# Kernel optimization log

Measured on AMD Instinct MI355X. Metric: run time of the kernel, lower is better.

Reference implementation:

```python
"""Hybrid streaming-encoder trunk with parallel head groups (Hymba-style integration).

Each layer has two sub-layers, both modulated by a per-sequence conditioning vector c
through adaLN shift / scale / gate, with RMSNorm pre-normalisation and plain residual adds:
  1. token mixing: ONE combined input projection whose columns are partitioned among
     (a) an RG-LRU head group (Griffin recurrent block: causal width-4 depthwise conv ->
         real-gated linear recurrence with block-diagonal gates, times a GeLU gate branch), and
     (b) a multi-scale causal pooling head group (PoolFormer: trailing-window means over
         2/4/8/16 frames minus the token, per-group linear map, per-channel scale);
     the group outputs are concatenated and passed through ONE output projection.
  2. channel mixing: dense SwiGLU FFN.
A final RMSNorm closes the trunk. All mixers are strictly causal (a subset of chunk-causal).

Inputs:  x (BATCH, SEQ, D_MODEL) float32, c (BATCH, D_MODEL) float32, per-layer weights.
Output:  (BATCH, SEQ, D_MODEL).
"""
import jax, jax.numpy as jnp
from jax import lax

D_MODEL = 2048
BATCH = 2
SEQ = 16384
DEPTH = 1


D_MIX = D_MODEL
D_LRU = D_MIX // 2
D_POOL = D_MIX - D_LRU
LRU_HEADS = 16
LRU_HEAD_DIM = D_LRU // LRU_HEADS
CONV_WIDTH = 4
LRU_C = 8.0
POOL_WINDOWS = (2, 4, 8, 16)
POOL_GROUPS = len(POOL_WINDOWS)
POOL_GROUP_DIM = D_POOL // POOL_GROUPS
D_FF = ((8 * D_MODEL + 3 * 256 - 1) // (3 * 256)) * 256
N_MOD = 6
EPS = 1e-6


def rmsnorm(x, g):
    xf = x.astype(jnp.float32)
    y = xf * lax.rsqrt(jnp.mean(xf * xf, axis=-1, keepdims=True) + EPS)
    return (y * g.astype(jnp.float32)).astype(x.dtype)


def modulate(h, shift, scale):
    return h * (1 + scale[:, None, :]) + shift[:, None, :]


def causal_dwconv(x, w, b):
    y = lax.conv_general_dilated(
        x, w[:, None, :].astype(x.dtype), window_strides=(1,),
        padding=[(CONV_WIDTH - 1, 0)],
        dimension_numbers=("NWC", "WIO", "NWC"),
        feature_group_count=x.shape[-1])
    return y + b.astype(x.dtype)


def rg_lru(x, w_a, b_a, w_i, b_i, lam):
    bsz, seq, _ = x.shape
    xf = x.astype(jnp.float32)
    xh = xf.reshape(bsz, seq, LRU_HEADS, LRU_HEAD_DIM)
    r = jax.nn.sigmoid(jnp.einsum("bshi,hij->bshj", xh, w_a.astype(jnp.float32)).reshape(bsz, seq, D_LRU)
                       + b_a.astype(jnp.float32))
    i = jax.nn.sigmoid(jnp.einsum("bshi,hij->bshj", xh, w_i.astype(jnp.float32)).reshape(bsz, seq, D_LRU)
                       + b_i.astype(jnp.float32))
    log_a = LRU_C * r * jax.nn.log_sigmoid(lam.astype(jnp.float32))
    a = jnp.exp(log_a)
    mult = jnp.sqrt(-jnp.expm1(2.0 * log_a))
    u = mult * (i * xf)

    def combine(left, right):
        a1, b1 = left
        a2, b2 = right
        return a1 * a2, a2 * b1 + b2

    _, h = lax.associative_scan(combine, (a, u), axis=1)
    return h


def pool_mixer(x, w_pool, ls_pool):
    bsz, seq, _ = x.shape
    xf = x.astype(jnp.float32)
    cs0 = jnp.concatenate([jnp.zeros((bsz, 1, D_POOL), jnp.float32), jnp.cumsum(xf, axis=1)], axis=1)
    pos1 = jnp.arange(1, seq + 1, dtype=jnp.float32)
    outs = []
    for g, w in enumerate(POOL_WINDOWS):
        sl = slice(g * POOL_GROUP_DIM, (g + 1) * POOL_GROUP_DIM)
        c0 = cs0[..., sl]
        upper = c0[:, 1:]
        lower = jnp.concatenate([jnp.zeros((bsz, w - 1, POOL_GROUP_DIM), jnp.float32),
                                 c0[:, :seq - w + 1]], axis=1)
        count = jnp.minimum(pos1, float(w))[None, :, None]
        outs.append((upper - lower) / count - xf[..., sl])
    pooled = jnp.stack(outs, axis=2)
    y = jnp.einsum("bsgc,gcd->bsgd", pooled, w_pool.astype(jnp.float32)) * ls_pool.astype(jnp.float32)
    return y.reshape(bsz, seq, D_POOL)


def setup_inputs(seed: int = 0) -> dict:
    key = jax.random.key(seed)
    ks = jax.random.split(key, 24)
    f32 = jnp.float32
    nrm = lambda k, shape, s: jax.random.normal(k, shape, f32) * s
    a0 = jax.random.uniform(ks[12], (DEPTH, D_LRU), f32, 0.9, 0.999)
    s0 = a0 ** (1.0 / LRU_C)
    lam = jnp.log(s0) - jnp.log1p(-s0)
    return {
        "x": nrm(ks[0], (BATCH, SEQ, D_MODEL), 1.0),
        "c": nrm(ks[1], (BATCH, D_MODEL), 1.0),
        "w_ada": nrm(ks[2], (DEPTH, D_MODEL, N_MOD * D_MODEL), 0.5 * D_MODEL ** -0.5),
        "b_ada": nrm(ks[3], (DEPTH, N_MOD * D_MODEL), 0.02),
        "g_norm_mix": 1.0 + nrm(ks[4], (DEPTH, D_MODEL), 0.05),
        "w_in": nrm(ks[5], (DEPTH, D_MODEL, 2 * D_LRU + D_POOL), D_MODEL ** -0.5),
        "w_conv": nrm(ks[6], (DEPTH, CONV_WIDTH, D_LRU), CONV_WIDTH ** -0.5),
        "b_conv": nrm(ks[7], (DEPTH, D_LRU), 0.02),
        "w_rg_a": nrm(ks[8], (DEPTH, LRU_HEADS, LRU_HEAD_DIM, LRU_HEAD_DIM), LRU_HEAD_DIM ** -0.5),
        "b_rg_a": nrm(ks[9], (DEPTH, D_LRU), 0.02),
        "w_rg_i": nrm(ks[10], (DEPTH, LRU_HEADS, LRU_HEAD_DIM, LRU_HEAD_DIM), LRU_HEAD_DIM ** -0.5),
        "b_rg_i": nrm(ks[11], (DEPTH, D_LRU), 0.02),
        "lru_lambda": lam,
        "w_pool": nrm(ks[13], (DEPTH, POOL_GROUPS, POOL_GROUP_DIM, POOL_GROUP_DIM), POOL_GROUP_DIM ** -0.5),
        "ls_pool": 1.0 + nrm(ks[14], (DEPTH, POOL_GROUPS, POOL_GROUP_DIM), 0.1),
        "w_out": nrm(ks[15], (DEPTH, D_MIX, D_MODEL), D_MIX ** -0.5),
        "g_norm_ffn": 1.0 + nrm(ks[16], (DEPTH, D_MODEL), 0.05),
        "w_ffn_gate": nrm(ks[17], (DEPTH, D_MODEL, D_FF), D_MODEL ** -0.5),
        "w_ffn_up": nrm(ks[18], (DEPTH, D_MODEL, D_FF), D_MODEL ** -0.5),
        "w_ffn_down": nrm(ks[19], (DEPTH, D_FF, D_MODEL), D_FF ** -0.5),
        "g_norm_final": 1.0 + nrm(ks[20], (D_MODEL,), 0.05),
    }


def reference(x, c, w_ada, b_ada, g_norm_mix, w_in, w_conv, b_conv, w_rg_a, b_rg_a,
              w_rg_i, b_rg_i, lru_lambda, w_pool, ls_pool, w_out, g_norm_ffn,
              w_ffn_gate, w_ffn_up, w_ffn_down, g_norm_final):
    dt = x.dtype
    c_act = jax.nn.silu(c)
    for l in range(DEPTH):
        mod = c_act @ w_ada[l] + b_ada[l]
        sh1, sc1, gt1, sh2, sc2, gt2 = jnp.split(mod, N_MOD, axis=-1)

        h = modulate(rmsnorm(x, g_norm_mix[l]), sh1, sc1)
        proj = h @ w_in[l]
        xr = proj[..., :D_LRU]
        gr = proj[..., D_LRU:2 * D_LRU]
        xp = proj[..., 2 * D_LRU:]
        xr = causal_dwconv(xr, w_conv[l], b_conv[l])
        hr = rg_lru(xr, w_rg_a[l], b_rg_a[l], w_rg_i[l], b_rg_i[l], lru_lambda[l])
        y_lru = (hr * jax.nn.gelu(gr.astype(jnp.float32))).astype(dt)
        y_pool = pool_mixer(xp, w_pool[l], ls_pool[l]).astype(dt)
        y = jnp.concatenate([y_lru, y_pool], axis=-1) @ w_out[l]
        x = x + gt1[:, None, :] * y

        h = modulate(rmsnorm(x, g_norm_ffn[l]), sh2, sc2)
        f = (jax.nn.silu(h @ w_ffn_gate[l]) * (h @ w_ffn_up[l])) @ w_ffn_down[l]
        x = x + gt2[:, None, :] * f
    return rmsnorm(x, g_norm_final)
```

## Files before the change

### kernel.hip

```cpp
#include <hip/hip_runtime.h>
#include <hip/hip_cooperative_groups.h>
#include <cstdio>
#include <cstdint>
namespace cg = cooperative_groups;

#define LAS __attribute__((address_space(3)))
typedef unsigned short bf16_t;
typedef short bf16x8 __attribute__((ext_vector_type(8)));
typedef float f32x4 __attribute__((ext_vector_type(4)));
typedef unsigned u32x4 __attribute__((ext_vector_type(4)));
typedef unsigned u32x2 __attribute__((ext_vector_type(2)));

constexpr int Dm = 2048, NB = 2, SEQ = 16384, T = NB * SEQ, DLRU = 1024, NPROJ = 3072, DFF = 5632, NGU = 2 * DFF, NMOD = 6 * Dm;
constexpr int TC = 256, NCH = SEQ / TC;
constexpr int NTHREADS = 512, NWAVES = 8;
constexpr float EPS = 1e-6f;
constexpr float LOG2E = 1.4426950408889634f;

struct Params {
    const float *x, *c, *w_ada, *b_ada, *g_mix, *w_in, *w_conv, *b_conv, *w_rg_a, *b_rg_a, *w_rg_i, *b_rg_i, *lam, *w_pool, *ls_pool, *w_out, *g_ffn, *w_gate, *w_up, *w_down, *g_final;
    float* out;
    bf16_t *WinT, *WoutT, *WguT, *WdT, *WpT, *WAf;
    float *mod, *aggP, *aggE;
    bf16_t *HB, *proj, *pooled, *ycat, *act;
    float* x1;
};

__device__ __forceinline__ unsigned cvt_pk_bf16(float lo, float hi) { unsigned r; asm("v_cvt_pk_bf16_f32 %0, %1, %2" : "=v"(r) : "v"(lo), "v"(hi)); return r; }
__device__ __forceinline__ float bf_lo(unsigned w) { return __uint_as_float(w << 16); }
__device__ __forceinline__ float bf_hi(unsigned w) { return __uint_as_float(w & 0xffff0000u); }
__device__ __forceinline__ float fast_sigmoid(float v) { return __builtin_amdgcn_rcpf(1.0f + __builtin_amdgcn_exp2f(-LOG2E * v)); }
__device__ __forceinline__ float wave_sum(float v) {
#pragma unroll
    for (int o = 1; o < 64; o <<= 1) v += __shfl_xor(v, o);
    return v;
}

namespace pg8 {
constexpr int BM = 256, BK = 64, HALF = 128, HTB = HALF * BK * 2  , STAGE_BYTES = 8 * HTB, NXCD = 8, WGM = 8;

__host__ __device__ __forceinline__ int lds_byte(int r, int c) { const int st = (r >> 4) * 2 + (c >> 5), rr = r & 15, cc = c & 31, ob = rr * 64 + cc * 2; return st * 1024 + (ob ^ (((ob >> 9) & 1) << 5)); }
__host__ __device__ __forceinline__ void stage_rc(int b, int& R, int& C) { const int st = b / 1024, sb = b % 1024, swz = sb ^ (((sb >> 9) & 1) << 5); R = (st >> 1) * 16 + swz / 64; C = (st & 1) * 32 + (swz % 64) / 2; }
__host__ __device__ __forceinline__ int perm32(int rho) { const int n = rho >> 4, i = rho & 15; return 8 * (i >> 2) + 4 * n + (i & 3); }

struct Unit { int pm, pn; };
struct Gemm { const bf16_t* A; const bf16_t* Bt; int M, N, K, lda, ldb, a_pn_off; };

struct StaticOrder {
    int nM, nN, nwg, G, c;
    __host__ __device__ void init(int M, int N, int G_, int c_) { nM = M / BM; nN = N / BM; nwg = nM * nN; G = G_; c = c_; }
    __host__ __device__ bool next(int i, Unit& u) const {
        const long L = (long)i * G + c; if (L >= nwg) return false;
        int wgid = (int)L; { const int q = nwg / NXCD, r = nwg % NXCD, xcd = wgid % NXCD, off = wgid / NXCD; wgid = (xcd < r ? xcd * (q + 1) : r * (q + 1) + (xcd - r) * q) + off; }
        const int nig = WGM * nN, gid = wgid / nig, fm = gid * WGM, gsz = (nM - fm) < WGM ? (nM - fm) : WGM;
        u.pm = fm + ((wgid % nig) % gsz); u.pn = (wgid % nig) / gsz; return true;
    }
};

struct EpiBf16 {
    static constexpr bool PERM = true;
    bf16_t* O; int ldc;
    __device__ __forceinline__ void operator()(const f32x4 (&acc)[2][2][4][2], const Unit& u, int wr, int wc, int fr, int fq) const {
        const int row0 = u.pm * BM + wr * 64 + fr, col0 = u.pn * BM + wc * 32 + 8 * fq;
#pragma unroll
        for (int ai = 0; ai < 2; ++ai)
#pragma unroll
            for (int m = 0; m < 4; ++m) { bf16_t* rowp = O + (size_t)(row0 + ai * HALF + m * 16) * ldc + col0;
#pragma unroll
                for (int bj = 0; bj < 2; ++bj) { const f32x4 v0 = acc[ai][bj][m][0], v1 = acc[ai][bj][m][1];
                    u32x4 w; w.x = cvt_pk_bf16(v0[0], v0[1]); w.y = cvt_pk_bf16(v0[2], v0[3]); w.z = cvt_pk_bf16(v1[0], v1[1]); w.w = cvt_pk_bf16(v1[2], v1[3]);
                    *(u32x4*)(rowp + bj * HALF) = w; } }
    }
};
struct EpiResid {
    static constexpr bool PERM = false;
    float* out; const float* base; const float* gate;
    __device__ __forceinline__ void operator()(const f32x4 (&acc)[2][2][4][2], const Unit& u, int wr, int wc, int fr, int fq) const {
        const int row0 = u.pm * BM + wr * 64 + fr, col0 = u.pn * BM + wc * 32 + 4 * fq;
        const float* gp = gate + (size_t)(u.pm >> 6) * NMOD + col0;
        f32x4 gv[2][2];
#pragma unroll
        for (int bj = 0; bj < 2; ++bj)
#pragma unroll
            for (int n = 0; n < 2; ++n) gv[bj][n] = *(const f32x4*)(gp + bj * HALF + n * 16);
#pragma unroll
        for (int ai = 0; ai < 2; ++ai)
#pragma unroll
            for (int m = 0; m < 4; ++m) { const size_t ro = (size_t)(row0 + ai * HALF + m * 16) * Dm + col0;
#pragma unroll
                for (int bj = 0; bj < 2; ++bj)
#pragma unroll
                    for (int n = 0; n < 2; ++n) { const f32x4 bv = *(const f32x4*)(base + ro + bj * HALF + n * 16);
                        *(f32x4*)(out + ro + bj * HALF + n * 16) = bv + gv[bj][n] * acc[ai][bj][m][n]; } }
    }
};
struct EpiSwiglu {
    static constexpr bool PERM = true;
    bf16_t* O;
    __device__ __forceinline__ void operator()(const f32x4 (&acc)[2][2][4][2], const Unit& u, int wr, int wc, int fr, int fq) const {
        const int row0 = u.pm * BM + wr * 64 + fr, col0 = u.pn * HALF + wc * 32 + 8 * fq;
#pragma unroll
        for (int ai = 0; ai < 2; ++ai)
#pragma unroll
            for (int m = 0; m < 4; ++m) { bf16_t* rowp = O + (size_t)(row0 + ai * HALF + m * 16) * DFF + col0;
                f32x4 v0, v1;
#pragma unroll
                for (int j = 0; j < 4; ++j) { const float g0 = acc[ai][0][m][0][j], g1 = acc[ai][0][m][1][j];
                    v0[j] = g0 * fast_sigmoid(g0) * acc[ai][1][m][0][j]; v1[j] = g1 * fast_sigmoid(g1) * acc[ai][1][m][1][j]; }
                u32x4 w; w.x = cvt_pk_bf16(v0[0], v0[1]); w.y = cvt_pk_bf16(v0[2], v0[3]); w.z = cvt_pk_bf16(v1[0], v1[1]); w.w = cvt_pk_bf16(v1[2], v1[3]);
                *(u32x4*)rowp = w; }
    }
};

template <class Epi, class Sched, bool ALIGN_EPI = true>
__device__ __forceinline__ void gemm_phase(LAS unsigned char* lds, const Gemm g, const Sched& S, const Epi& E) {
    const int tid = threadIdx.x, wid = __builtin_amdgcn_readfirstlane(tid >> 6), lane = tid & 63, wr = wid >> 2, wc = wid & 3, fr = lane & 15, fq = lane >> 4;
    const int K = g.K, nt = K / BK;
    unsigned voffA[2], voffB[2];
#pragma unroll
    for (int i = 0; i < 2; ++i) { int R, C; stage_rc(tid * 16 + i * 8192, R, C); const int Rb = Epi::PERM ? ((R & ~31) + perm32(R & 31)) : R;
        voffA[i] = (unsigned)(R * g.lda + C) * 2u; voffB[i] = (unsigned)(Rb * g.ldb + C) * 2u; }
    const size_t kstep = (size_t)(BK * 2);
    const size_t hstepA = (size_t)HALF * g.lda * 2, hstepB = (size_t)HALF * g.ldb * 2;
    const size_t tstepA = 2 * hstepA, tstepB = 2 * hstepB;
    const unsigned ldsw = (unsigned)wid * 1024u;
    const int aoff = lds_byte(wr * 64 + fr, fq * 8), boff = lds_byte(wc * 32 + fr, fq * 8);
#define PG8_SA(b, h) (((b) * 2 + (h)) * HTB)
#define PG8_SB(b, h) ((4 + (b) * 2 + (h)) * HTB)
#define PG8_STAGE(bufoff, gbase, voff) do { _Pragma("unroll") for (int _i = 0; _i < 2; ++_i) \
        __builtin_amdgcn_global_load_lds((const unsigned*)((const char*)(gbase) + (voff)[_i]), (LAS unsigned*)(lds + (bufoff) + ldsw + _i * 8192), 16, 0, 0); } while (0)
#define PG8_LDA(dst, b, h) do { _Pragma("unroll") for (int m = 0; m < 4; ++m) _Pragma("unroll") for (int k = 0; k < 2; ++k) dst[m][k] = *(const LAS bf16x8*)(lds + PG8_SA(b, h) + aoff + m * 2048 + k * 1024); } while (0)
#define PG8_LDB(dst, b, h) do { _Pragma("unroll") for (int n = 0; n < 2; ++n) _Pragma("unroll") for (int k = 0; k < 2; ++k) dst[n][k] = *(const LAS bf16x8*)(lds + PG8_SB(b, h) + boff + n * 2048 + k * 1024); } while (0)
#define PG8_MMA(ai, bj, At, Bt) do { __builtin_amdgcn_s_setprio(1); _Pragma("unroll") for (int m = 0; m < 4; ++m) _Pragma("unroll") for (int n = 0; n < 2; ++n) _Pragma("unroll") for (int k = 0; k < 2; ++k) \
        acc[ai][bj][m][n] = __builtin_amdgcn_mfma_f32_16x16x32_bf16(Bt[n][k], At[m][k], acc[ai][bj][m][n], 0, 0, 0); __builtin_amdgcn_s_setprio(0); } while (0)
#define PG8_WAIT_V(n) asm volatile("s_waitcnt vmcnt(" #n ")" ::: "memory")
#define PG8_WAIT_L(n) asm volatile("s_waitcnt lgkmcnt(" #n ")" ::: "memory")
#define PG8_BAR __builtin_amdgcn_s_barrier()
#define PG8_SCHED __builtin_amdgcn_sched_barrier(0)
    Unit cur, nxt; int ui = 0;
    if (!S.next(0, cur)) return;
    f32x4 acc[2][2][4][2];
#pragma unroll
    for (int a = 0; a < 2; ++a)
#pragma unroll
        for (int b = 0; b < 2; ++b)
#pragma unroll
            for (int m = 0; m < 4; ++m)
#pragma unroll
                for (int n = 0; n < 2; ++n) acc[a][b][m][n] = (f32x4){0.f, 0.f, 0.f, 0.f};
    bf16x8 At[4][2], B0[2][2], B1[2][2];
    const char* cA = (const char*)g.A + (size_t)cur.pm * tstepA + (size_t)cur.pn * g.a_pn_off; const char* cB = (const char*)g.Bt + (size_t)cur.pn * tstepB;
    PG8_STAGE(PG8_SB(0, 0), cB, voffB); PG8_STAGE(PG8_SB(0, 1), cB + hstepB, voffB); PG8_STAGE(PG8_SA(0, 0), cA, voffA); PG8_STAGE(PG8_SA(0, 1), cA + hstepA, voffA);
    if (wr == 1) PG8_BAR;
    PG8_WAIT_V(2); PG8_BAR;
    PG8_STAGE(PG8_SB(1, 0), cB + kstep, voffB); PG8_STAGE(PG8_SA(1, 0), cA + kstep, voffA); PG8_STAGE(PG8_SB(1, 1), cB + hstepB + kstep, voffB);
    PG8_WAIT_V(6); PG8_BAR;
    for (;;) {
        const bool has_next = S.next(ui + 1, nxt);
        const char* nA = has_next ? (const char*)g.A + (size_t)nxt.pm * tstepA + (size_t)nxt.pn * g.a_pn_off : cA; const char* nB = has_next ? (const char*)g.Bt + (size_t)nxt.pn * tstepB : cB;
        for (int t = 0; t < nt; t += 2) {
            const bool last = (t == nt - 2);
            const char* a1 = cA + (size_t)(t + 1) * kstep;
            const char* a2 = last ? nA : cA + (size_t)(t + 2) * kstep; const char* b2 = last ? nB : cB + (size_t)(t + 2) * kstep;
            const char* a3 = a2 + kstep; const char* b3 = b2 + kstep;
            PG8_LDB(B0, 0, 0); PG8_LDB(B1, 0, 1); PG8_SCHED; PG8_LDA(At, 0, 0); PG8_STAGE(PG8_SA(1, 1), a1 + hstepA, voffA);
            PG8_WAIT_V(8); PG8_WAIT_L(0); PG8_BAR; PG8_MMA(0, 0, At, B0); PG8_MMA(0, 1, At, B1); PG8_BAR; PG8_SCHED;
            PG8_LDA(At, 0, 1); PG8_STAGE(PG8_SB(0, 0), b2, voffB); PG8_STAGE(PG8_SB(0, 1), b2 + hstepB, voffB); PG8_STAGE(PG8_SA(0, 0), a2, voffA);
            PG8_WAIT_V(8); PG8_WAIT_L(0); PG8_BAR; PG8_MMA(1, 0, At, B0); PG8_MMA(1, 1, At, B1); PG8_BAR; PG8_SCHED;
            PG8_LDB(B0, 1, 0); PG8_LDB(B1, 1, 1); PG8_SCHED; PG8_LDA(At, 1, 0); PG8_STAGE(PG8_SA(0, 1), a2 + hstepA, voffA);
            PG8_WAIT_V(8); PG8_WAIT_L(0); PG8_BAR; PG8_MMA(0, 0, At, B0); PG8_MMA(0, 1, At, B1); PG8_BAR; PG8_SCHED;
            PG8_LDA(At, 1, 1); PG8_STAGE(PG8_SB(1, 0), b3, voffB); PG8_STAGE(PG8_SB(1, 1), b3 + hstepB, voffB); PG8_STAGE(PG8_SA(1, 0), a3, voffA);
            PG8_WAIT_V(8); PG8_WAIT_L(0); PG8_BAR; PG8_MMA(1, 0, At, B0); PG8_MMA(1, 1, At, B1); PG8_BAR; PG8_SCHED;
        }
        if constexpr (ALIGN_EPI) { if (wr == 0) PG8_BAR; }
        E(acc, cur, wr, wc, fr, fq);
        if (!has_next) break;
#pragma unroll
        for (int a = 0; a < 2; ++a)
#pragma unroll
            for (int b = 0; b < 2; ++b)
#pragma unroll
                for (int m = 0; m < 4; ++m)
#pragma unroll
                    for (int n = 0; n < 2; ++n) acc[a][b][m][n] = (f32x4){0.f, 0.f, 0.f, 0.f};
        cur = nxt; cA = nA; cB = nB; ++ui;
        if constexpr (ALIGN_EPI) { if (wr == 1) PG8_BAR; }
    }
    PG8_WAIT_V(0);
    if constexpr (!ALIGN_EPI) { if (wr == 0) PG8_BAR; }
    PG8_BAR;
#undef PG8_SA
#undef PG8_SB
#undef PG8_STAGE
#undef PG8_LDA
#undef PG8_LDB
#undef PG8_MMA
#undef PG8_WAIT_V
#undef PG8_WAIT_L
#undef PG8_BAR
#undef PG8_SCHED
}
}

__device__ __forceinline__ void mod_task(const Params& p, LAS float* lds, int jg) {
    const int tid = threadIdx.x;
    LAS float* sc = lds;
    LAS float* red = lds + 4096;
    for (int i = tid; i < NB * Dm; i += NTHREADS) { const float v = p.c[i]; sc[i] = v * fast_sigmoid(v); }
    __syncthreads();
    const int c4 = tid & 31, ks = tid >> 5;
    const float* wp = p.w_ada + (size_t)(ks * 128) * NMOD + jg * 128 + c4 * 4;
    f32x4 a0 = (f32x4){0.f, 0.f, 0.f, 0.f}, a1 = a0;
#pragma unroll 8
    for (int kk = 0; kk < 128; ++kk) {
        const f32x4 w = *(const f32x4*)(wp + (size_t)kk * NMOD);
        const float s0 = sc[ks * 128 + kk], s1 = sc[Dm + ks * 128 + kk];
        a0 += s0 * w; a1 += s1 * w;
    }
    *(LAS f32x4*)(red + (ks * 2 + 0) * 128 + c4 * 4) = a0;
    *(LAS f32x4*)(red + (ks * 2 + 1) * 128 + c4 * 4) = a1;
    __syncthreads();
    if (tid < 256) { const int b = tid >> 7, j = tid & 127; float s = p.b_ada[jg * 128 + j];
#pragma unroll
        for (int k2 = 0; k2 < 16; ++k2) s += red[(k2 * 2 + b) * 128 + j];
        p.mod[(size_t)b * NMOD + jg * 128 + j] = s; }
    __syncthreads();
}
__device__ __forceinline__ void transpose_tile(const float* src, int N, bf16_t* dst, int ldd, int mode, const float* scale, int tile, LAS float* lds) {
    const int tid = threadIdx.x, ntn = N >> 6, kt = tile / ntn, ntile = tile - kt * ntn, k0 = kt * 64, n0 = ntile * 64;
    { const int kr = tid >> 4, n4 = (tid & 15) * 4;
#pragma unroll
      for (int i = 0; i < 2; ++i) { const f32x4 v = *(const f32x4*)(src + (size_t)(k0 + kr + 32 * i) * N + n0 + n4);
          LAS float* d = lds + (kr + 32 * i) * 65 + n4; d[0] = v[0]; d[1] = v[1]; d[2] = v[2]; d[3] = v[3]; } }
    __syncthreads();
    { const int n = tid >> 3, k8 = tid & 7; const LAS float* s = lds + (k8 * 8) * 65 + n; const int nn = n0 + n;
      const float sc = scale ? scale[nn] : 1.0f;
      u32x4 o; o.x = cvt_pk_bf16(s[0] * sc, s[65] * sc); o.y = cvt_pk_bf16(s[2 * 65] * sc, s[3 * 65] * sc); o.z = cvt_pk_bf16(s[4 * 65] * sc, s[5 * 65] * sc); o.w = cvt_pk_bf16(s[6 * 65] * sc, s[7 * 65] * sc);
      const int drow = mode == 0 ? nn : (256 * (nn >> 7) + (nn & 127) + (mode == 2 ? 128 : 0));
      *(u32x4*)(dst + (size_t)drow * ldd + k0 + k8 * 8) = o; }
    __syncthreads();
}
__device__ __forceinline__ void phase0(const Params& p, LAS float* lds) {
    const int G = gridDim.x;
    constexpr int T_MOD = NMOD / 128;
    constexpr int T_IN = (Dm / 64) * (NPROJ / 64), T_OUT = (Dm / 64) * (Dm / 64), T_G = (Dm / 64) * (DFF / 64), T_D = (DFF / 64) * (Dm / 64), T_P = 4 * 16;
    constexpr int NTASK = T_MOD + T_IN + T_OUT + 2 * T_G + T_D + T_P;
    for (int task = blockIdx.x; task < NTASK; task += G) {
        int r = task;
        if (r < T_MOD) { mod_task(p, lds, r); continue; } r -= T_MOD;
        if (r < T_IN) { transpose_tile(p.w_in, NPROJ, p.WinT, Dm, 0, nullptr, r, lds); continue; } r -= T_IN;
        if (r < T_OUT) { transpose_tile(p.w_out, Dm, p.WoutT, Dm, 0, nullptr, r, lds); continue; } r -= T_OUT;
        if (r < T_G) { transpose_tile(p.w_gate, DFF, p.WguT, Dm, 1, nullptr, r, lds); continue; } r -= T_G;
        if (r < T_G) { transpose_tile(p.w_up, DFF, p.WguT, Dm, 2, nullptr, r, lds); continue; } r -= T_G;
        if (r < T_D) { transpose_tile(p.w_down, Dm, p.WdT, DFF, 0, nullptr, r, lds); continue; } r -= T_D;
        { const int gidx = r >> 4; transpose_tile(p.w_pool + (size_t)gidx * 65536, 256, p.WpT + (size_t)gidx * 65536, 256, 0, p.ls_pool + gidx * 256, r & 15, lds); }
    }
    for (int e = blockIdx.x * NTHREADS + threadIdx.x; e < 2 * 16 * 4096; e += G * NTHREADS) {
        const int el = e & 7, ln = (e >> 3) & 63, ks = (e >> 9) & 1, mt = (e >> 10) & 3, h = (e >> 12) & 15, gate = e >> 16;
        const int in = ks * 32 + (ln >> 4) * 8 + el, out = mt * 16 + (ln & 15);
        const float* w = gate ? p.w_rg_i : p.w_rg_a;
        p.WAf[e] = (bf16_t)(cvt_pk_bf16(w[(size_t)(h * 64 + in) * 64 + out], 0.f) & 0xffffu);
    }
}

template <int MODE>
__device__ __forceinline__ void phase_norm(const float* xin, const float* g, const float* sh, const float* sc, bf16_t* hb, float* outf) {
    const int lane = threadIdx.x & 63, wave = threadIdx.x >> 6;
    const int gw = blockIdx.x * NWAVES + wave, NGW = gridDim.x * NWAVES, rpw = (T + NGW - 1) / NGW;
    f32x4 fv[4][2], sv[4][2];
    int curb = -1;
    for (int i = 0; i < rpw; ++i) {
        const int row = gw * rpw + i; if (row >= T) break;
        const int b = row >> 14;
        if (b != curb) { curb = b;
#pragma unroll
            for (int j = 0; j < 4; ++j)
#pragma unroll
                for (int q = 0; q < 2; ++q) { const int k = (j * 64 + lane) * 8 + q * 4; const f32x4 gg = *(const f32x4*)(g + k);
                    if (MODE == 0) { const f32x4 s = *(const f32x4*)(sc + (size_t)b * NMOD + k); fv[j][q] = gg * (1.0f + s); sv[j][q] = *(const f32x4*)(sh + (size_t)b * NMOD + k); }
                    else { fv[j][q] = gg; sv[j][q] = (f32x4){0.f, 0.f, 0.f, 0.f}; } } }
        const float* xr = xin + (size_t)row * Dm;
        f32x4 v[4][2]; float ss = 0.f;
#pragma unroll
        for (int j = 0; j < 4; ++j)
#pragma unroll
            for (int q = 0; q < 2; ++q) { v[j][q] = *(const f32x4*)(xr + (j * 64 + lane) * 8 + q * 4); const f32x4 t = v[j][q] * v[j][q]; ss += (t[0] + t[1]) + (t[2] + t[3]); }
        ss = wave_sum(ss);
        const float rstd = 1.0f / sqrtf(ss * (1.0f / Dm) + EPS);
#pragma unroll
        for (int j = 0; j < 4; ++j) {
            const f32x4 o0 = v[j][0] * rstd * fv[j][0] + sv[j][0], o1 = v[j][1] * rstd * fv[j][1] + sv[j][1];
            if (MODE == 0) { u32x4 w; w.x = cvt_pk_bf16(o0[0], o0[1]); w.y = cvt_pk_bf16(o0[2], o0[3]); w.z = cvt_pk_bf16(o1[0], o1[1]); w.w = cvt_pk_bf16(o1[2], o1[3]);
                *(u32x4*)(hb + (size_t)row * Dm + (j * 64 + lane) * 8) = w; }
            else { float* op = outf + (size_t)row * Dm + (j * 64 + lane) * 8; *(f32x4*)op = o0; *(f32x4*)(op + 4) = o1; }
        }
    }
}

template <int CTRL> __device__ __forceinline__ float dppf(float oldv, float v) {
    return __builtin_bit_cast(float, __builtin_amdgcn_update_dpp(__builtin_bit_cast(int, oldv), __builtin_bit_cast(int, v), CTRL, 0xf, 0xf, false));
}
constexpr int LMT = 2;
template <bool FINAL>
__device__ __forceinline__ void lru_item(const Params& p, LAS float* tile  , int item) {
    const int lane = threadIdx.x & 63, fr = lane & 15, fq = lane >> 4;
    const int c = item & (NCH - 1), mg0 = ((item >> 6) & 1) * LMT, h = (item >> 7) & 15, b = item >> 11;
    const size_t rowbase = (size_t)b * SEQ;
    const int cch = h * 64 + 4 * fr;
    const f32x4 cw0 = *(const f32x4*)(p.w_conv + 0 * DLRU + cch), cw1 = *(const f32x4*)(p.w_conv + 1 * DLRU + cch), cw2 = *(const f32x4*)(p.w_conv + 2 * DLRU + cch), cw3 = *(const f32x4*)(p.w_conv + 3 * DLRU + cch);
    const f32x4 cbv = *(const f32x4*)(p.b_conv + cch);
    f32x4 ba[LMT], bi[LMT], cl[LMT];
    bf16x8 wa[LMT][2], wi[LMT][2];
#pragma unroll
    for (int mt = 0; mt < LMT; ++mt) { const int ch = h * 64 + (mg0 + mt) * 16 + fq * 4;
        ba[mt] = *(const f32x4*)(p.b_rg_a + ch); bi[mt] = *(const f32x4*)(p.b_rg_i + ch);
        const f32x4 lm = *(const f32x4*)(p.lam + ch);
#pragma unroll
        for (int j = 0; j < 4; ++j) { const float xl = lm[j]; cl[mt][j] = 8.0f * (fminf(xl, 0.f) - log1pf(expf(-fabsf(xl)))); }
#pragma unroll
        for (int ks = 0; ks < 2; ++ks) {
            wa[mt][ks] = *(const bf16x8*)(p.WAf + ((size_t)(((0 * 16 + h) * 4 + mg0 + mt) * 2 + ks) * 64 + lane) * 8);
            wi[mt][ks] = *(const bf16x8*)(p.WAf + ((size_t)(((1 * 16 + h) * 4 + mg0 + mt) * 2 + ks) * 64 + lane) * 8); } }
    f32x4 st0[LMT], st1[LMT];
#pragma unroll
    for (int mt = 0; mt < LMT; ++mt) { st0[mt] = (f32x4){0.f, 0.f, 0.f, 0.f}; st1[mt] = (f32x4){1.f, 1.f, 1.f, 1.f}; }
    if (FINAL) {
        float hin = 0.f; const int ch = h * 64 + lane;
        for (int cc = 0; cc < c; ++cc) { const size_t o = ((size_t)(b * NCH + cc)) * DLRU + ch; hin = p.aggP[o] * hin + p.aggE[o]; }
#pragma unroll
        for (int mt = 0; mt < LMT; ++mt)
#pragma unroll
            for (int j = 0; j < 4; ++j) st0[mt][j] = __shfl(hin, (mg0 + mt) * 16 + fq * 4 + j);
    }
#pragma unroll 1
    for (int nt = 0; nt < TC / 16; ++nt) {
        const int t0 = c * TC + nt * 16;
        f32x4 xv[7];
#pragma unroll
        for (int i = 0; i < 7; ++i) { const int tk = t0 + 4 * fq - 3 + i;
            if (tk >= 0) { const u32x2 w = *(const u32x2*)(p.proj + (rowbase + tk) * NPROJ + cch); xv[i] = (f32x4){bf_lo(w.x), bf_hi(w.x), bf_lo(w.y), bf_hi(w.y)}; }
            else xv[i] = (f32x4){0.f, 0.f, 0.f, 0.f}; }
        asm volatile("" ::: "memory"); __builtin_amdgcn_wave_barrier();
#pragma unroll
        for (int j = 0; j < 4; ++j) { const f32x4 xc = cbv + cw0 * xv[j] + cw1 * xv[j + 1] + cw2 * xv[j + 2] + cw3 * xv[j + 3];
            *(LAS f32x4*)(tile + (4 * fq + j) * 68 + 4 * fr) = xc; }
        asm volatile("" ::: "memory"); __builtin_amdgcn_wave_barrier();
        bf16x8 bfr[2]; f32x4 xd[LMT];
#pragma unroll
        for (int ks = 0; ks < 2; ++ks) { const f32x4 lo = *(const LAS f32x4*)(tile + fr * 68 + ks * 32 + fq * 8), hi = *(const LAS f32x4*)(tile + fr * 68 + ks * 32 + fq * 8 + 4);
            u32x4 w; w.x = cvt_pk_bf16(lo[0], lo[1]); w.y = cvt_pk_bf16(lo[2], lo[3]); w.z = cvt_pk_bf16(hi[0], hi[1]); w.w = cvt_pk_bf16(hi[2], hi[3]);
            bfr[ks] = __builtin_bit_cast(bf16x8, w); }
#pragma unroll
        for (int mt = 0; mt < LMT; ++mt) xd[mt] = *(const LAS f32x4*)(tile + fr * 68 + (mg0 + mt) * 16 + fq * 4);
        asm volatile("" ::: "memory"); __builtin_amdgcn_wave_barrier();
        const size_t trow = rowbase + t0 + fr;
#pragma unroll
        for (int mt = 0; mt < LMT; ++mt) {
            f32x4 dr = (f32x4){0.f, 0.f, 0.f, 0.f}, di = dr;
            dr = __builtin_amdgcn_mfma_f32_16x16x32_bf16(wa[mt][0], bfr[0], dr, 0, 0, 0); dr = __builtin_amdgcn_mfma_f32_16x16x32_bf16(wa[mt][1], bfr[1], dr, 0, 0, 0);
            di = __builtin_amdgcn_mfma_f32_16x16x32_bf16(wi[mt][0], bfr[0], di, 0, 0, 0); di = __builtin_amdgcn_mfma_f32_16x16x32_bf16(wi[mt][1], bfr[1], di, 0, 0, 0);
            f32x4 av, uv;
#pragma unroll
            for (int j = 0; j < 4; ++j) {
                const float r = fast_sigmoid(dr[j] + ba[mt][j]), ig = fast_sigmoid(di[j] + bi[mt][j]);
                float a = __builtin_amdgcn_exp2f(LOG2E * r * cl[mt][j]);
                float u = sqrtf(fmaxf(1.0f - a * a, 0.f)) * ig * xd[mt][j];
                float ap, up;
                ap = dppf<0x111>(1.f, a); up = dppf<0x111>(0.f, u); u = fmaf(a, up, u); a *= ap;
                ap = dppf<0x112>(1.f, a); up = dppf<0x112>(0.f, u); u = fmaf(a, up, u); a *= ap;
                ap = dppf<0x114>(1.f, a); up = dppf<0x114>(0.f, u); u = fmaf(a, up, u); a *= ap;
                ap = dppf<0x118>(1.f, a); up = dppf<0x118>(0.f, u); u = fmaf(a, up, u); a *= ap;
                av[j] = a; uv[j] = u;
            }
            if (FINAL) {
                const int ch = h * 64 + (mg0 + mt) * 16 + fq * 4;
                const u32x2 gw = *(const u32x2*)(p.proj + trow * NPROJ + DLRU + ch);
                const f32x4 gg = (f32x4){bf_lo(gw.x), bf_hi(gw.x), bf_lo(gw.y), bf_hi(gw.y)};
                f32x4 y;
#pragma unroll
                for (int j = 0; j < 4; ++j) { const float hh = fmaf(av[j], st0[mt][j], uv[j]);
                    st0[mt][j] = __shfl(hh, lane | 15);
                    const float gx = gg[j]; const float ge = gx * fast_sigmoid(1.5957691216057308f * (gx + 0.044715f * gx * gx * gx));
                    y[j] = hh * ge; }
                u32x2 w; w.x = cvt_pk_bf16(y[0], y[1]); w.y = cvt_pk_bf16(y[2], y[3]);
                *(u32x2*)(p.ycat + trow * Dm + ch) = w;
            } else {
#pragma unroll
                for (int j = 0; j < 4; ++j) { st0[mt][j] = fmaf(av[j], st0[mt][j], uv[j]); st1[mt][j] *= av[j]; }
            }
        }
    }
    if (!FINAL && fr == 15) {
#pragma unroll
        for (int mt = 0; mt < LMT; ++mt) { const size_t o = ((size_t)(b * NCH + c)) * DLRU + h * 64 + (mg0 + mt) * 16 + fq * 4;
            *(f32x4*)(p.aggE + o) = st0[mt]; *(f32x4*)(p.aggP + o) = st1[mt]; }
    }
}
__device__ __forceinline__ void pool_items(const Params& p) {
    const int lane = threadIdx.x & 63, wave = threadIdx.x >> 6;
    const int gw = blockIdx.x * NWAVES + wave, NGW = gridDim.x * NWAVES;
    for (int item = gw; item < NB * (SEQ / 2) * 4; item += NGW) {
        const int gidx = item & 3, tp = (item >> 2) & (SEQ / 2 - 1), b = item >> 15;
        const int t = 2 * tp + (lane >> 5), w = 2 << gidx, col = 2 * DLRU + gidx * 256 + (lane & 31) * 8;
        const bf16_t* base = p.proj + ((size_t)b * SEQ) * NPROJ + col;
        float s[8], x0[8];
#pragma unroll
        for (int e = 0; e < 8; ++e) s[e] = 0.f;
        for (int q = 0; q < w; ++q) { const int tk = t - q;
            if (tk >= 0) { const u32x4 v = *(const u32x4*)(base + (size_t)tk * NPROJ);
                const float f[8] = {bf_lo(v.x), bf_hi(v.x), bf_lo(v.y), bf_hi(v.y), bf_lo(v.z), bf_hi(v.z), bf_lo(v.w), bf_hi(v.w)};
#pragma unroll
                for (int e = 0; e < 8; ++e) { s[e] += f[e]; if (q == 0) x0[e] = f[e]; } } }
        const float inv = 1.0f / (float)(t + 1 < w ? t + 1 : w);
        u32x4 o; o.x = cvt_pk_bf16(s[0] * inv - x0[0], s[1] * inv - x0[1]); o.y = cvt_pk_bf16(s[2] * inv - x0[2], s[3] * inv - x0[3]);
        o.z = cvt_pk_bf16(s[4] * inv - x0[4], s[5] * inv - x0[5]); o.w = cvt_pk_bf16(s[6] * inv - x0[6], s[7] * inv - x0[7]);
        *(u32x4*)(p.pooled + ((size_t)b * SEQ + t) * DLRU + gidx * 256 + (lane & 31) * 8) = o;
    }
}

constexpr int NPHASE = 10;
#ifndef PHMASK
#define PHMASK 0x3ff
#endif
#define PH_ON(k) (((PHMASK) >> (k)) & 1)
#define SYNC_BEFORE(k) if (ph_lo < (k) && (k) < ph_hi) grid.sync();
__global__ void __launch_bounds__(NTHREADS, 2) fwd_megakernel(Params p, int ph_lo, int ph_hi) {
    extern __shared__ __attribute__((aligned(16))) unsigned char shm[];
    LAS unsigned char* lds = (LAS unsigned char*)shm;
    cg::grid_group grid = cg::this_grid();
    const int G = gridDim.x, wave = threadIdx.x >> 6;
    SYNC_BEFORE(0)
    if (PH_ON(0) && ph_lo <= 0 && 0 < ph_hi) { phase0(p, (LAS float*)lds); }
    SYNC_BEFORE(1)
    if (PH_ON(1) && ph_lo <= 1 && 1 < ph_hi) { phase_norm<0>(p.x, p.g_mix, p.mod + 0 * Dm, p.mod + 1 * Dm, p.HB, nullptr); }
    SYNC_BEFORE(2)
    if (PH_ON(2) && ph_lo <= 2 && 2 < ph_hi) { pg8::Gemm g{p.HB, p.WinT, T, NPROJ, Dm, Dm, Dm, 0}; pg8::StaticOrder S; S.init(T, NPROJ, G, blockIdx.x); pg8::EpiBf16 E{p.proj, NPROJ};
            pg8::gemm_phase<pg8::EpiBf16, pg8::StaticOrder>(lds, g, S, E); }
    SYNC_BEFORE(3)
    if (PH_ON(3) && ph_lo <= 3 && 3 < ph_hi) {
            for (int item = blockIdx.x * NWAVES + wave; item < NB * 16 * (4 / LMT) * NCH; item += G * NWAVES) lru_item<false>(p, (LAS float*)lds + wave * (16 * 68), item);
            pool_items(p); }
    SYNC_BEFORE(4)
    if (PH_ON(4) && ph_lo <= 4 && 4 < ph_hi) {
            for (int item = blockIdx.x * NWAVES + wave; item < NB * 16 * (4 / LMT) * NCH; item += G * NWAVES) lru_item<true>(p, (LAS float*)lds + wave * (16 * 68), item);
            __syncthreads();
            pg8::Gemm g{p.pooled, p.WpT, T, DLRU, 256, DLRU, 256, 512}; pg8::StaticOrder S; S.init(T, DLRU, G, blockIdx.x); pg8::EpiBf16 E{p.ycat + DLRU, Dm};
            pg8::gemm_phase<pg8::EpiBf16, pg8::StaticOrder>(lds, g, S, E); }
    SYNC_BEFORE(5)
    if (PH_ON(5) && ph_lo <= 5 && 5 < ph_hi) { pg8::Gemm g{p.ycat, p.WoutT, T, Dm, Dm, Dm, Dm, 0}; pg8::StaticOrder S; S.init(T, Dm, G, blockIdx.x); pg8::EpiResid E{p.x1, p.x, p.mod + 2 * Dm};
            pg8::gemm_phase<pg8::EpiResid, pg8::StaticOrder>(lds, g, S, E); }
    SYNC_BEFORE(6)
    if (PH_ON(6) && ph_lo <= 6 && 6 < ph_hi) { phase_norm<0>(p.x1, p.g_ffn, p.mod + 3 * Dm, p.mod + 4 * Dm, p.HB, nullptr); }
    SYNC_BEFORE(7)
    if (PH_ON(7) && ph_lo <= 7 && 7 < ph_hi) { pg8::Gemm g{p.HB, p.WguT, T, NGU, Dm, Dm, Dm, 0}; pg8::StaticOrder S; S.init(T, NGU, G, blockIdx.x); pg8::EpiSwiglu E{p.act};
            pg8::gemm_phase<pg8::EpiSwiglu, pg8::StaticOrder>(lds, g, S, E); }
    SYNC_BEFORE(8)
    if (PH_ON(8) && ph_lo <= 8 && 8 < ph_hi) { pg8::Gemm g{p.act, p.WdT, T, Dm, DFF, DFF, DFF, 0}; pg8::StaticOrder S; S.init(T, Dm, G, blockIdx.x); pg8::EpiResid E{p.out, p.x1, p.mod + 5 * Dm};
            pg8::gemm_phase<pg8::EpiResid, pg8::StaticOrder>(lds, g, S, E); }
    SYNC_BEFORE(9)
    if (PH_ON(9) && ph_lo <= 9 && 9 < ph_hi) { phase_norm<1>(p.out, p.g_final, nullptr, nullptr, nullptr, p.out); }
}

extern "C" void kernel_launch(void* const* d_in, const int* in_sizes, int n_in, void* d_out, int out_size, void* d_ws, size_t ws_size, hipStream_t stream) {
    constexpr size_t LDS_BYTES = pg8::STAGE_BYTES;
    static int grid_blocks = 0;
    if (!grid_blocks) {
        int dev = 0, cus = 0, per_cu = 0;
        hipGetDevice(&dev);
        hipDeviceGetAttribute(&cus, hipDeviceAttributeMultiprocessorCount, dev);
        hipFuncSetAttribute((const void*)fwd_megakernel, hipFuncAttributeMaxDynamicSharedMemorySize, (int)LDS_BYTES);
        hipOccupancyMaxActiveBlocksPerMultiprocessor(&per_cu, (const void*)fwd_megakernel, NTHREADS, LDS_BYTES);
        if (per_cu < 1) per_cu = 1;
        if (cus < 1) cus = 256;
        grid_blocks = cus * per_cu;
    }
    Params p{};
    const float* const* in = (const float* const*)d_in;
    p.x = in[0]; p.c = in[1]; p.w_ada = in[2]; p.b_ada = in[3]; p.g_mix = in[4]; p.w_in = in[5]; p.w_conv = in[6]; p.b_conv = in[7];
    p.w_rg_a = in[8]; p.b_rg_a = in[9]; p.w_rg_i = in[10]; p.b_rg_i = in[11]; p.lam = in[12]; p.w_pool = in[13]; p.ls_pool = in[14];
    p.w_out = in[15]; p.g_ffn = in[16]; p.w_gate = in[17]; p.w_up = in[18]; p.w_down = in[19]; p.g_final = in[20];
    p.out = (float*)d_out;
    unsigned char* ws = (unsigned char*)d_ws; size_t off = 0;
    auto take = [&](size_t bytes) { unsigned char* r = ws + off; off += (bytes + 255) & ~(size_t)255; return r; };
    p.WinT = (bf16_t*)take((size_t)NPROJ * Dm * 2);
    p.WoutT = (bf16_t*)take((size_t)Dm * Dm * 2);
    p.WguT = (bf16_t*)take((size_t)NGU * Dm * 2);
    p.WdT = (bf16_t*)take((size_t)Dm * DFF * 2);
    p.WpT = (bf16_t*)take((size_t)DLRU * 256 * 2);
    p.WAf = (bf16_t*)take((size_t)2 * 16 * 4096 * 2);
    p.mod = (float*)take((size_t)NB * NMOD * 4);
    p.aggP = (float*)take((size_t)NB * NCH * DLRU * 4);
    p.aggE = (float*)take((size_t)NB * NCH * DLRU * 4);
    p.HB = (bf16_t*)take((size_t)T * Dm * 2);
    p.x1 = (float*)take((size_t)T * Dm * 4);
    unsigned char* r1 = take(0);
    p.proj = (bf16_t*)take((size_t)T * NPROJ * 2);
    p.pooled = (bf16_t*)take((size_t)T * DLRU * 2);
    p.ycat = (bf16_t*)take((size_t)T * Dm * 2);
    p.act = (bf16_t*)r1;
    int ph_lo = 0, ph_hi = NPHASE;
    void* args[] = {&p, &ph_lo, &ph_hi};
    hipError_t e = hipLaunchCooperativeKernel((const void*)fwd_megakernel, dim3(grid_blocks), dim3(NTHREADS), args, (unsigned)LDS_BYTES, stream);
    if (e != hipSuccess) fprintf(stderr, "cooperative launch failed: %s (grid %d)\n", hipGetErrorString(e), grid_blocks);
}
```

Baseline: 3.298 ms.

## Prefetch LRU loads across tiles, use sliding-window pooling, add phase-duplication probe

```diff
diff --git a/kernel.hip b/kernel.hip
--- a/kernel.hip
+++ b/kernel.hip
@@ -316,7 +316,7 @@
         ba[mt] = *(const f32x4*)(p.b_rg_a + ch); bi[mt] = *(const f32x4*)(p.b_rg_i + ch);
         const f32x4 lm = *(const f32x4*)(p.lam + ch);
 #pragma unroll
-        for (int j = 0; j < 4; ++j) { const float xl = lm[j]; cl[mt][j] = 8.0f * (fminf(xl, 0.f) - log1pf(expf(-fabsf(xl)))); }
+        for (int j = 0; j < 4; ++j) { const float xl = lm[j]; cl[mt][j] = (8.0f * LOG2E) * (fminf(xl, 0.f) - log1pf(expf(-fabsf(xl)))); }
 #pragma unroll
         for (int ks = 0; ks < 2; ++ks) {
             wa[mt][ks] = *(const bf16x8*)(p.WAf + ((size_t)(((0 * 16 + h) * 4 + mg0 + mt) * 2 + ks) * 64 + lane) * 8);
@@ -324,9 +324,19 @@
     f32x4 st0[LMT], st1[LMT];
 #pragma unroll
     for (int mt = 0; mt < LMT; ++mt) { st0[mt] = (f32x4){0.f, 0.f, 0.f, 0.f}; st1[mt] = (f32x4){1.f, 1.f, 1.f, 1.f}; }
+    u32x2 raw[7]; u32x2 graw[LMT];
+    const bf16_t* xsrc = p.proj + (rowbase + (size_t)c * TC) * NPROJ + cch;
+    const bf16_t* gsrc = p.proj + (rowbase + (size_t)c * TC + fr) * NPROJ + DLRU + h * 64 + mg0 * 16 + fq * 4;
+#pragma unroll
+    for (int i = 0; i < 7; ++i) { const int dt = 4 * fq - 3 + i;
+        if (c * TC + dt >= 0) raw[i] = *(const u32x2*)(xsrc + (long)dt * NPROJ); else raw[i] = (u32x2){0u, 0u}; }
     if (FINAL) {
+#pragma unroll
+        for (int mt = 0; mt < LMT; ++mt) graw[mt] = *(const u32x2*)(gsrc + mt * 16);
         float hin = 0.f; const int ch = h * 64 + lane;
-        for (int cc = 0; cc < c; ++cc) { const size_t o = ((size_t)(b * NCH + cc)) * DLRU + ch; hin = p.aggP[o] * hin + p.aggE[o]; }
+        const float* pP = p.aggP + (size_t)(b * NCH) * DLRU + ch; const float* pE = p.aggE + (size_t)(b * NCH) * DLRU + ch;
+#pragma unroll 8
+        for (int cc = 0; cc < c; ++cc) hin = pP[(size_t)cc * DLRU] * hin + pE[(size_t)cc * DLRU];
 #pragma unroll
         for (int mt = 0; mt < LMT; ++mt)
 #pragma unroll
@@ -334,12 +344,23 @@
     }
 #pragma unroll 1
     for (int nt = 0; nt < TC / 16; ++nt) {
-        const int t0 = c * TC + nt * 16;
         f32x4 xv[7];
 #pragma unroll
-        for (int i = 0; i < 7; ++i) { const int tk = t0 + 4 * fq - 3 + i;
-            if (tk >= 0) { const u32x2 w = *(const u32x2*)(p.proj + (rowbase + tk) * NPROJ + cch); xv[i] = (f32x4){bf_lo(w.x), bf_hi(w.x), bf_lo(w.y), bf_hi(w.y)}; }
-            else xv[i] = (f32x4){0.f, 0.f, 0.f, 0.f}; }
+        for (int i = 0; i < 7; ++i) xv[i] = (f32x4){bf_lo(raw[i].x), bf_hi(raw[i].x), bf_lo(raw[i].y), bf_hi(raw[i].y)};
+        f32x4 gg[LMT];
+        if (FINAL) {
+#pragma unroll
+            for (int mt = 0; mt < LMT; ++mt) gg[mt] = (f32x4){bf_lo(graw[mt].x), bf_hi(graw[mt].x), bf_lo(graw[mt].y), bf_hi(graw[mt].y)};
+        }
+        if (nt + 1 < TC / 16) {
+            const bf16_t* xn = xsrc + (size_t)(nt + 1) * 16 * NPROJ;
+#pragma unroll
+            for (int i = 0; i < 7; ++i) raw[i] = *(const u32x2*)(xn + (long)(4 * fq - 3 + i) * NPROJ);
+            if (FINAL) {
+#pragma unroll
+                for (int mt = 0; mt < LMT; ++mt) graw[mt] = *(const u32x2*)(gsrc + (size_t)(nt + 1) * 16 * NPROJ + mt * 16);
+            }
+        }
         asm volatile("" ::: "memory"); __builtin_amdgcn_wave_barrier();
 #pragma unroll
         for (int j = 0; j < 4; ++j) { const f32x4 xc = cbv + cw0 * xv[j] + cw1 * xv[j + 1] + cw2 * xv[j + 2] + cw3 * xv[j + 3];
@@ -353,7 +374,7 @@
 #pragma unroll
         for (int mt = 0; mt < LMT; ++mt) xd[mt] = *(const LAS f32x4*)(tile + fr * 68 + (mg0 + mt) * 16 + fq * 4);
         asm volatile("" ::: "memory"); __builtin_amdgcn_wave_barrier();
-        const size_t trow = rowbase + t0 + fr;
+        const size_t trow = rowbase + (size_t)c * TC + nt * 16 + fr;
 #pragma unroll
         for (int mt = 0; mt < LMT; ++mt) {
             f32x4 dr = (f32x4){0.f, 0.f, 0.f, 0.f}, di = dr;
@@ -363,8 +384,8 @@
 #pragma unroll
             for (int j = 0; j < 4; ++j) {
                 const float r = fast_sigmoid(dr[j] + ba[mt][j]), ig = fast_sigmoid(di[j] + bi[mt][j]);
-                float a = __builtin_amdgcn_exp2f(LOG2E * r * cl[mt][j]);
-                float u = sqrtf(fmaxf(1.0f - a * a, 0.f)) * ig * xd[mt][j];
+                float a = __builtin_amdgcn_exp2f(r * cl[mt][j]);
+                float u = __builtin_amdgcn_sqrtf(1.0f - a * a) * ig * xd[mt][j];
                 float ap, up;
                 ap = dppf<0x111>(1.f, a); up = dppf<0x111>(0.f, u); u = fmaf(a, up, u); a *= ap;
                 ap = dppf<0x112>(1.f, a); up = dppf<0x112>(0.f, u); u = fmaf(a, up, u); a *= ap;
@@ -374,13 +395,11 @@
             }
             if (FINAL) {
                 const int ch = h * 64 + (mg0 + mt) * 16 + fq * 4;
-                const u32x2 gw = *(const u32x2*)(p.proj + trow * NPROJ + DLRU + ch);
-                const f32x4 gg = (f32x4){bf_lo(gw.x), bf_hi(gw.x), bf_lo(gw.y), bf_hi(gw.y)};
                 f32x4 y;
 #pragma unroll
                 for (int j = 0; j < 4; ++j) { const float hh = fmaf(av[j], st0[mt][j], uv[j]);
                     st0[mt][j] = __shfl(hh, lane | 15);
-                    const float gx = gg[j]; const float ge = gx * fast_sigmoid(1.5957691216057308f * (gx + 0.044715f * gx * gx * gx));
+                    const float gx = gg[mt][j]; const float ge = gx * fast_sigmoid(1.5957691216057308f * (gx + 0.044715f * gx * gx * gx));
                     y[j] = hh * ge; }
                 u32x2 w; w.x = cvt_pk_bf16(y[0], y[1]); w.y = cvt_pk_bf16(y[2], y[3]);
                 *(u32x2*)(p.ycat + trow * Dm + ch) = w;
@@ -396,25 +415,42 @@
             *(f32x4*)(p.aggE + o) = st0[mt]; *(f32x4*)(p.aggP + o) = st1[mt]; }
     }
 }
+template <int W>
+__device__ __forceinline__ void pool_block(const Params& p, int b, int gidx, int t0) {
+    const int lane = threadIdx.x & 63;
+    const bf16_t* src = p.proj + ((size_t)b * SEQ) * NPROJ + 2 * DLRU + gidx * 256 + lane * 4;
+    bf16_t* dst = p.pooled + ((size_t)b * SEQ) * DLRU + gidx * 256 + lane * 4;
+    f32x4 ring[W]; f32x4 S = (f32x4){0.f, 0.f, 0.f, 0.f};
+#pragma unroll
+    for (int k = 0; k < W - 1; ++k) { const int tk = t0 - W + 1 + k; f32x4 v = (f32x4){0.f, 0.f, 0.f, 0.f};
+        if (tk >= 0) { const u32x2 w = *(const u32x2*)(src + (size_t)tk * NPROJ); v = (f32x4){bf_lo(w.x), bf_hi(w.x), bf_lo(w.y), bf_hi(w.y)}; }
+        ring[k] = v; S += v; }
+    ring[W - 1] = (f32x4){0.f, 0.f, 0.f, 0.f};
+#pragma unroll 1
+    for (int grp = 0; grp < 4; ++grp) {
+        u32x2 rw[16];
+#pragma unroll
+        for (int ii = 0; ii < 16; ++ii) rw[ii] = *(const u32x2*)(src + (size_t)(t0 + grp * 16 + ii) * NPROJ);
+#pragma unroll
+        for (int ii = 0; ii < 16; ++ii) { const int t = t0 + grp * 16 + ii;
+            const f32x4 x = (f32x4){bf_lo(rw[ii].x), bf_hi(rw[ii].x), bf_lo(rw[ii].y), bf_hi(rw[ii].y)};
+            S += x;
+            const float inv = (t + 1 < W) ? 1.0f / (float)(t + 1) : 1.0f / (float)W;
+            const f32x4 o = S * inv - x;
+            u32x2 w; w.x = cvt_pk_bf16(o[0], o[1]); w.y = cvt_pk_bf16(o[2], o[3]);
+            *(u32x2*)(dst + (size_t)t * DLRU) = w;
+            S -= ring[ii % W]; ring[(ii + W - 1) % W] = x; }
+    }
+}
 __device__ __forceinline__ void pool_items(const Params& p) {
-    const int lane = threadIdx.x & 63, wave = threadIdx.x >> 6;
+    const int wave = threadIdx.x >> 6;
     const int gw = blockIdx.x * NWAVES + wave, NGW = gridDim.x * NWAVES;
-    for (int item = gw; item < NB * (SEQ / 2) * 4; item += NGW) {
-        const int gidx = item & 3, tp = (item >> 2) & (SEQ / 2 - 1), b = item >> 15;
-        const int t = 2 * tp + (lane >> 5), w = 2 << gidx, col = 2 * DLRU + gidx * 256 + (lane & 31) * 8;
-        const bf16_t* base = p.proj + ((size_t)b * SEQ) * NPROJ + col;
-        float s[8], x0[8];
-#pragma unroll
-        for (int e = 0; e < 8; ++e) s[e] = 0.f;
-        for (int q = 0; q < w; ++q) { const int tk = t - q;
-            if (tk >= 0) { const u32x4 v = *(const u32x4*)(base + (size_t)tk * NPROJ);
-                const float f[8] = {bf_lo(v.x), bf_hi(v.x), bf_lo(v.y), bf_hi(v.y), bf_lo(v.z), bf_hi(v.z), bf_lo(v.w), bf_hi(v.w)};
-#pragma unroll
-                for (int e = 0; e < 8; ++e) { s[e] += f[e]; if (q == 0) x0[e] = f[e]; } } }
-        const float inv = 1.0f / (float)(t + 1 < w ? t + 1 : w);
-        u32x4 o; o.x = cvt_pk_bf16(s[0] * inv - x0[0], s[1] * inv - x0[1]); o.y = cvt_pk_bf16(s[2] * inv - x0[2], s[3] * inv - x0[3]);
-        o.z = cvt_pk_bf16(s[4] * inv - x0[4], s[5] * inv - x0[5]); o.w = cvt_pk_bf16(s[6] * inv - x0[6], s[7] * inv - x0[7]);
-        *(u32x4*)(p.pooled + ((size_t)b * SEQ + t) * DLRU + gidx * 256 + (lane & 31) * 8) = o;
+    for (int item = gw; item < NB * 4 * (SEQ / 64); item += NGW) {
+        const int gidx = item & 3, blk = (item >> 2) & (SEQ / 64 - 1), b = item >> 10;
+        if (gidx == 0) pool_block<2>(p, b, 0, blk * 64);
+        else if (gidx == 1) pool_block<4>(p, b, 1, blk * 64);
+        else if (gidx == 2) pool_block<8>(p, b, 2, blk * 64);
+        else pool_block<16>(p, b, 3, blk * 64);
     }
 }
 
@@ -424,41 +460,40 @@
 #endif
 #define PH_ON(k) (((PHMASK) >> (k)) & 1)
 #define SYNC_BEFORE(k) if (ph_lo < (k) && (k) < ph_hi) grid.sync();
+#ifndef DUPMASK
+#define DUPMASK 0
+#endif
+#define NREP(k) ((((DUPMASK) >> (k)) & 1) ? 2 : 1)
+template <int K>
+__device__ __forceinline__ void run_phase(const Params& p, LAS unsigned char* lds) {
+    const int G = gridDim.x, wave = threadIdx.x >> 6;
+    if constexpr (K == 0) { phase0(p, (LAS float*)lds); }
+    if constexpr (K == 1) { phase_norm<0>(p.x, p.g_mix, p.mod + 0 * Dm, p.mod + 1 * Dm, p.HB, nullptr); }
+    if constexpr (K == 2) { pg8::Gemm g{p.HB, p.WinT, T, NPROJ, Dm, Dm, Dm, 0}; pg8::StaticOrder S; S.init(T, NPROJ, G, blockIdx.x); pg8::EpiBf16 E{p.proj, NPROJ};
+        pg8::gemm_phase<pg8::EpiBf16, pg8::StaticOrder>(lds, g, S, E); }
+    if constexpr (K == 3) {
+        for (int item = blockIdx.x * NWAVES + wave; item < NB * 16 * (4 / LMT) * NCH; item += G * NWAVES) lru_item<false>(p, (LAS float*)lds + wave * (16 * 68), item);
+        pool_items(p); }
+    if constexpr (K == 4) {
+        for (int item = blockIdx.x * NWAVES + wave; item < NB * 16 * (4 / LMT) * NCH; item += G * NWAVES) lru_item<true>(p, (LAS float*)lds + wave * (16 * 68), item);
+        __syncthreads();
+        pg8::Gemm g{p.pooled, p.WpT, T, DLRU, 256, DLRU, 256, 512}; pg8::StaticOrder S; S.init(T, DLRU, G, blockIdx.x); pg8::EpiBf16 E{p.ycat + DLRU, Dm};
+        pg8::gemm_phase<pg8::EpiBf16, pg8::StaticOrder>(lds, g, S, E); }
+    if constexpr (K == 5) { pg8::Gemm g{p.ycat, p.WoutT, T, Dm, Dm, Dm, Dm, 0}; pg8::StaticOrder S; S.init(T, Dm, G, blockIdx.x); pg8::EpiResid E{p.x1, p.x, p.mod + 2 * Dm};
+        pg8::gemm_phase<pg8::EpiResid, pg8::StaticOrder>(lds, g, S, E); }
+    if constexpr (K == 6) { phase_norm<0>(p.x1, p.g_ffn, p.mod + 3 * Dm, p.mod + 4 * Dm, p.HB, nullptr); }
+    if constexpr (K == 7) { pg8::Gemm g{p.HB, p.WguT, T, NGU, Dm, Dm, Dm, 0}; pg8::StaticOrder S; S.init(T, NGU, G, blockIdx.x); pg8::EpiSwiglu E{p.act};
+        pg8::gemm_phase<pg8::EpiSwiglu, pg8::StaticOrder>(lds, g, S, E); }
+    if constexpr (K == 8) { pg8::Gemm g{p.act, p.WdT, T, Dm, DFF, DFF, DFF, 0}; pg8::StaticOrder S; S.init(T, Dm, G, blockIdx.x); pg8::EpiResid E{p.out, p.x1, p.mod + 5 * Dm};
+        pg8::gemm_phase<pg8::EpiResid, pg8::StaticOrder>(lds, g, S, E); }
+    if constexpr (K == 9) { phase_norm<1>(p.out, p.g_final, nullptr, nullptr, nullptr, p.out); }
+}
+#define DO_PHASE(k) SYNC_BEFORE(k) if (PH_ON(k) && ph_lo <= (k) && (k) < ph_hi) { run_phase<k>(p, lds); if (NREP(k) > 1) { grid.sync(); run_phase<k>(p, lds); } }
 __global__ void __launch_bounds__(NTHREADS, 2) fwd_megakernel(Params p, int ph_lo, int ph_hi) {
     extern __shared__ __attribute__((aligned(16))) unsigned char shm[];
     LAS unsigned char* lds = (LAS unsigned char*)shm;
     cg::grid_group grid = cg::this_grid();
-    const int G = gridDim.x, wave = threadIdx.x >> 6;
-    SYNC_BEFORE(0)
-    if (PH_ON(0) && ph_lo <= 0 && 0 < ph_hi) { phase0(p, (LAS float*)lds); }
-    SYNC_BEFORE(1)
-    if (PH_ON(1) && ph_lo <= 1 && 1 < ph_hi) { phase_norm<0>(p.x, p.g_mix, p.mod + 0 * Dm, p.mod + 1 * Dm, p.HB, nullptr); }
-    SYNC_BEFORE(2)
-    if (PH_ON(2) && ph_lo <= 2 && 2 < ph_hi) { pg8::Gemm g{p.HB, p.WinT, T, NPROJ, Dm, Dm, Dm, 0}; pg8::StaticOrder S; S.init(T, NPROJ, G, blockIdx.x); pg8::EpiBf16 E{p.proj, NPROJ};
-            pg8::gemm_phase<pg8::EpiBf16, pg8::StaticOrder>(lds, g, S, E); }
-    SYNC_BEFORE(3)
-    if (PH_ON(3) && ph_lo <= 3 && 3 < ph_hi) {
-            for (int item = blockIdx.x * NWAVES + wave; item < NB * 16 * (4 / LMT) * NCH; item += G * NWAVES) lru_item<false>(p, (LAS float*)lds + wave * (16 * 68), item);
-            pool_items(p); }
-    SYNC_BEFORE(4)
-    if (PH_ON(4) && ph_lo <= 4 && 4 < ph_hi) {
-            for (int item = blockIdx.x * NWAVES + wave; item < NB * 16 * (4 / LMT) * NCH; item += G * NWAVES) lru_item<true>(p, (LAS float*)lds + wave * (16 * 68), item);
-            __syncthreads();
-            pg8::Gemm g{p.pooled, p.WpT, T, DLRU, 256, DLRU, 256, 512}; pg8::StaticOrder S; S.init(T, DLRU, G, blockIdx.x); pg8::EpiBf16 E{p.ycat + DLRU, Dm};
-            pg8::gemm_phase<pg8::EpiBf16, pg8::StaticOrder>(lds, g, S, E); }
-    SYNC_BEFORE(5)
-    if (PH_ON(5) && ph_lo <= 5 && 5 < ph_hi) { pg8::Gemm g{p.ycat, p.WoutT, T, Dm, Dm, Dm, Dm, 0}; pg8::StaticOrder S; S.init(T, Dm, G, blockIdx.x); pg8::EpiResid E{p.x1, p.x, p.mod + 2 * Dm};
-            pg8::gemm_phase<pg8::EpiResid, pg8::StaticOrder>(lds, g, S, E); }
-    SYNC_BEFORE(6)
-    if (PH_ON(6) && ph_lo <= 6 && 6 < ph_hi) { phase_norm<0>(p.x1, p.g_ffn, p.mod + 3 * Dm, p.mod + 4 * Dm, p.HB, nullptr); }
-    SYNC_BEFORE(7)
-    if (PH_ON(7) && ph_lo <= 7 && 7 < ph_hi) { pg8::Gemm g{p.HB, p.WguT, T, NGU, Dm, Dm, Dm, 0}; pg8::StaticOrder S; S.init(T, NGU, G, blockIdx.x); pg8::EpiSwiglu E{p.act};
-            pg8::gemm_phase<pg8::EpiSwiglu, pg8::StaticOrder>(lds, g, S, E); }
-    SYNC_BEFORE(8)
-    if (PH_ON(8) && ph_lo <= 8 && 8 < ph_hi) { pg8::Gemm g{p.act, p.WdT, T, Dm, DFF, DFF, DFF, 0}; pg8::StaticOrder S; S.init(T, Dm, G, blockIdx.x); pg8::EpiResid E{p.out, p.x1, p.mod + 5 * Dm};
-            pg8::gemm_phase<pg8::EpiResid, pg8::StaticOrder>(lds, g, S, E); }
-    SYNC_BEFORE(9)
-    if (PH_ON(9) && ph_lo <= 9 && 9 < ph_hi) { phase_norm<1>(p.out, p.g_final, nullptr, nullptr, nullptr, p.out); }
+    DO_PHASE(0) DO_PHASE(1) DO_PHASE(2) DO_PHASE(3) DO_PHASE(4) DO_PHASE(5) DO_PHASE(6) DO_PHASE(7) DO_PHASE(8) DO_PHASE(9)
 }
 
 extern "C" void kernel_launch(void* const* d_in, const int* in_sizes, int n_in, void* d_out, int out_size, void* d_ws, size_t ws_size, hipStream_t stream) {
```

Result: faster. 3.058 ms (-7.3%).
